# Kernel optimization log

Measured on AMD Instinct MI355X. Metric: run time of the kernel, lower is better.

## Reference

```python
import jax, jax.numpy as jnp
from jax import lax
import numpy as np

D_MODEL = 1024
BATCH = 4
SEQ = 4096
DEPTH = 4

GRID_W = 64
CTX_LEN = 256
HEAD_DIM = 64
N_HEADS = D_MODEL // HEAD_DIM
A_HEADS = 3 * N_HEADS // 8
A_KV = 2
B_HEADS = N_HEADS // 4
C_HEADS = N_HEADS - A_HEADS - B_HEADS
C_KV = 2
MIX_WIDTH = N_HEADS * HEAD_DIM
WINDOW = 128
A_BLOCK = 128
NA_KH = 8
NA_KW = 16
NA_QCOLS = 16
NA_SLAB = NA_QCOLS + NA_KW
C_BLOCK = 128
FFN_HIDDEN = ((8 * D_MODEL + 3 * 256 - 1) // (3 * 256)) * 256
ROPE_THETA = 10000.0
EPS = 1e-6
NEG_INF = -1e30
_IN_WIDTHS = (A_HEADS * HEAD_DIM, A_KV * HEAD_DIM, A_KV * HEAD_DIM,
              B_HEADS * HEAD_DIM, B_HEADS * HEAD_DIM, B_HEADS * HEAD_DIM,
              C_HEADS * HEAD_DIM, C_KV * HEAD_DIM, C_KV * HEAD_DIM)
IN_WIDTH = sum(_IN_WIDTHS)
IN_SPLIT_POINTS = tuple(int(v) for v in np.cumsum(_IN_WIDTHS)[:-1])


def rms_norm(x, g):
    xf = x.astype(jnp.float32)
    y = xf * lax.rsqrt(jnp.mean(xf * xf, axis=-1, keepdims=True) + EPS)
    return (y * g.astype(jnp.float32)).astype(x.dtype)


def modulate(h, shift, scale):
    return h * (1 + scale) + shift


def axial_rope_tables(L):
    t = jnp.arange(L, dtype=jnp.int32)
    row = (t // GRID_W).astype(jnp.float32)
    col = (t % GRID_W).astype(jnp.float32)
    n_freq = HEAD_DIM // 4
    inv = ROPE_THETA ** (-jnp.arange(n_freq, dtype=jnp.float32) / n_freq)
    ang = jnp.concatenate([row[:, None] * inv[None, :], col[:, None] * inv[None, :]], axis=-1)
    return jnp.cos(ang), jnp.sin(ang)


def apply_rope(x, cos, sin):
    half = HEAD_DIM // 2
    shape = (cos.shape[0],) + (1,) * (x.ndim - 3) + (half,)
    cos = cos.reshape(shape).astype(x.dtype)
    sin = sin.reshape(shape).astype(x.dtype)
    x1, x2 = x[..., :half], x[..., half:]
    return jnp.concatenate([x1 * cos - x2 * sin, x2 * cos + x1 * sin], axis=-1)


def split_mixer_inputs(proj, qk_g):
    B, L, _ = proj.shape
    hd = HEAD_DIM
    q_w, k_w, v_w, q_n, k_n, v_n, q_g, k_g, v_g = jnp.split(proj, IN_SPLIT_POINTS, axis=-1)
    q_w = rms_norm(q_w.reshape(B, L, A_KV, A_HEADS // A_KV, hd), qk_g[0])
    k_w = rms_norm(k_w.reshape(B, L, A_KV, hd), qk_g[1])
    v_w = v_w.reshape(B, L, A_KV, hd)
    q_n = rms_norm(q_n.reshape(B, L, B_HEADS, 1, hd), qk_g[2])
    k_n = rms_norm(k_n.reshape(B, L, B_HEADS, hd), qk_g[3])
    v_n = v_n.reshape(B, L, B_HEADS, hd)
    q_g = rms_norm(q_g.reshape(B, L, C_KV, C_HEADS // C_KV, hd), qk_g[4])
    k_g = rms_norm(k_g.reshape(B, L, C_KV, hd), qk_g[5])
    v_g = v_g.reshape(B, L, C_KV, hd)
    return q_w, k_w, v_w, q_n, k_n, v_n, q_g, k_g, v_g


def context_attention(q, k, v, sink=None):
    B, Lq, Hkv, G, dh = q.shape
    s = jnp.einsum('bqhgd,bkhd->bhgqk', q, k).astype(jnp.float32) * (dh ** -0.5)
    if sink is not None:
        s_sink = jnp.broadcast_to(sink.astype(jnp.float32).reshape(1, Hkv, G, 1, 1), s.shape[:-1] + (1,))
        s = jnp.concatenate([s, s_sink], axis=-1)
    p = jax.nn.softmax(s, axis=-1)[..., :k.shape[1]].astype(v.dtype)
    o = jnp.einsum('bhgqk,bkhd->bqhgd', p, v)
    return o.reshape(B, Lq, Hkv * G * dh)


def window_attention(q, k, v, kt, vt, sink):
    B, L, Hkv, G, dh = q.shape
    nb = L // A_BLOCK
    qb = q.reshape(B, nb, A_BLOCK, Hkv, G, dh)
    pad = ((0, 0), (A_BLOCK, A_BLOCK), (0, 0), (0, 0))
    kp = jnp.pad(k, pad).reshape(B, nb + 2, A_BLOCK, Hkv, dh)
    vp = jnp.pad(v, pad).reshape(B, nb + 2, A_BLOCK, Hkv, dh)
    kb = jnp.concatenate([kp[:, :-2], kp[:, 1:-1], kp[:, 2:]], axis=2)
    vb = jnp.concatenate([vp[:, :-2], vp[:, 1:-1], vp[:, 2:]], axis=2)
    qpos = jnp.arange(L).reshape(nb, A_BLOCK)
    kpos = jnp.arange(nb)[:, None] * A_BLOCK + jnp.arange(-A_BLOCK, 2 * A_BLOCK)[None, :]
    valid = ((kpos[:, None, :] >= 0) & (kpos[:, None, :] < L)
             & (jnp.abs(qpos[:, :, None] - kpos[:, None, :]) <= WINDOW))
    scale = dh ** -0.5
    s_loc = jnp.einsum('bnqhgd,bnkhd->bnhgqk', qb, kb).astype(jnp.float32) * scale
    s_loc = jnp.where(valid[None, :, None, None], s_loc, NEG_INF)
    s_ctx = jnp.einsum('bnqhgd,bkhd->bnhgqk', qb, kt).astype(jnp.float32) * scale
    s_sink = jnp.broadcast_to(sink.astype(jnp.float32).reshape(1, 1, Hkv, G, 1, 1), s_loc.shape[:-1] + (1,))
    p = jax.nn.softmax(jnp.concatenate([s_loc, s_ctx, s_sink], axis=-1), axis=-1).astype(v.dtype)
    n_loc = 3 * A_BLOCK
    n_ctx = kt.shape[1]
    o = (jnp.einsum('bnhgqk,bnkhd->bnqhgd', p[..., :n_loc], vb)
         + jnp.einsum('bnhgqk,bkhd->bnqhgd', p[..., n_loc:n_loc + n_ctx], vt))
    return o.reshape(B, L, Hkv * G * dh)


def neighbourhood_attention(q, k, v, kt, vt, rpb):
    B, L, H, _, dh = q.shape
    rows = L // GRID_W
    kh = min(NA_KH, rows)
    ncb = GRID_W // NA_QCOLS
    r = jnp.arange(rows)
    key_rows = jnp.clip(r - kh // 2, 0, rows - kh)[:, None] + jnp.arange(kh)[None, :]
    q_cols = jnp.arange(ncb)[:, None] * NA_QCOLS + jnp.arange(NA_QCOLS)[None, :]
    key_cols = (jnp.clip(jnp.arange(ncb) * NA_QCOLS - NA_KW // 2, 0, GRID_W - NA_SLAB)[:, None]
                + jnp.arange(NA_SLAB)[None, :])
    win_start = jnp.clip(q_cols - NA_KW // 2, 0, GRID_W - NA_KW)
    col_in = ((key_cols[:, None, :] >= win_start[:, :, None])
              & (key_cols[:, None, :] < win_start[:, :, None] + NA_KW))
    n_loc = kh * NA_SLAB
    valid = jnp.broadcast_to(col_in[:, :, None, :], (ncb, NA_QCOLS, kh, NA_SLAB)).reshape(ncb, NA_QCOLS, n_loc)
    idx_r = key_rows[:, None, :, None]
    idx_c = key_cols[None, :, None, :]
    k_nb = k.reshape(B, rows, GRID_W, H, dh)[:, idx_r, idx_c].reshape(B, rows, ncb, n_loc, H, dh)
    v_nb = v.reshape(B, rows, GRID_W, H, dh)[:, idx_r, idx_c].reshape(B, rows, ncb, n_loc, H, dh)
    qg = q.reshape(B, rows, ncb, NA_QCOLS, H, dh)
    dr = key_rows - r[:, None] + (NA_KH - 1)
    dc = jnp.clip(key_cols[:, None, :] - q_cols[:, :, None] + (NA_KW - 1), 0, 2 * NA_KW - 2)
    bias = rpb[:, dr[:, None, None, :, None], dc[None, :, :, None, :]]
    bias = jnp.transpose(bias.reshape(H, rows, ncb, NA_QCOLS, n_loc), (1, 2, 0, 3, 4)).astype(jnp.float32)
    scale = dh ** -0.5
    s_loc = jnp.einsum('brcqhd,brckhd->brchqk', qg, k_nb).astype(jnp.float32) * scale + bias[None]
    s_loc = jnp.where(valid[None, None, :, None], s_loc, NEG_INF)
    s_ctx = jnp.einsum('brcqhd,bkhd->brchqk', qg, kt).astype(jnp.float32) * scale
    p = jax.nn.softmax(jnp.concatenate([s_loc, s_ctx], axis=-1), axis=-1).astype(v.dtype)
    o = (jnp.einsum('brchqk,brckhd->brcqhd', p[..., :n_loc], v_nb)
         + jnp.einsum('brchqk,bkhd->brcqhd', p[..., n_loc:], vt))
    return o.reshape(B, L, H * dh)


def global_block_attention(q, k, v, kt, vt):
    B, L, Hkv, G, dh = q.shape
    nb = L // C_BLOCK
    qb = jnp.moveaxis(q.reshape(B, nb, C_BLOCK, Hkv, G, dh), 1, 0)
    k_all = jnp.concatenate([k, kt], axis=1)
    v_all = jnp.concatenate([v, vt], axis=1)
    scale = dh ** -0.5

    def block(q_blk):
        s = jnp.einsum('bqhgd,bkhd->bhgqk', q_blk, k_all).astype(jnp.float32) * scale
        p = jax.nn.softmax(s, axis=-1).astype(v_all.dtype)
        return jnp.einsum('bhgqk,bkhd->bqhgd', p, v_all)

    o = lax.map(block, qb)
    return jnp.moveaxis(o, 0, 1).reshape(B, L, Hkv * G * dh)


def swiglu(h, w_gate, w_up, w_down):
    return (jax.nn.silu(h @ w_gate) * (h @ w_up)) @ w_down


def trunk_layer(x, xt, silu_c, silu_ct, w_mod, b_mod, g_attn, g_ffn, w_in, qk_g, sink, rpb,
                w_out, w_gate, w_up, w_down, cos, sin, update_ctx):
    sh_a, sc_a, ga_a, sh_f, sc_f, ga_f = jnp.split((silu_c @ w_mod + b_mod)[:, None, :], 6, axis=-1)
    tsh_a, tsc_a, tga_a, tsh_f, tsc_f, tga_f = jnp.split(silu_ct @ w_mod + b_mod, 6, axis=-1)
    h = modulate(rms_norm(x, g_attn), sh_a, sc_a)
    ht = modulate(rms_norm(xt, g_attn), tsh_a, tsc_a)
    q_w, k_w, v_w, q_n, k_n, v_n, q_g, k_g, v_g = split_mixer_inputs(h @ w_in, qk_g)
    tq_w, tk_w, tv_w, tq_n, tk_n, tv_n, tq_g, tk_g, tv_g = split_mixer_inputs(ht @ w_in, qk_g)
    q_w, k_w = apply_rope(q_w, cos, sin), apply_rope(k_w, cos, sin)
    q_g, k_g = apply_rope(q_g, cos, sin), apply_rope(k_g, cos, sin)
    o = jnp.concatenate([window_attention(q_w, k_w, v_w, tk_w, tv_w, sink),
                         neighbourhood_attention(q_n, k_n, v_n, tk_n, tv_n, rpb),
                         global_block_attention(q_g, k_g, v_g, tk_g, tv_g)], axis=-1)
    x = x + ga_a * (o @ w_out)
    x = x + ga_f * swiglu(modulate(rms_norm(x, g_ffn), sh_f, sc_f), w_gate, w_up, w_down)
    if update_ctx:
        ot = jnp.concatenate([context_attention(tq_w, tk_w, tv_w, sink),
                              context_attention(tq_n, tk_n, tv_n),
                              context_attention(tq_g, tk_g, tv_g)], axis=-1)
        xt = xt + tga_a * (ot @ w_out)
        xt = xt + tga_f * swiglu(modulate(rms_norm(xt, g_ffn), tsh_f, tsc_f), w_gate, w_up, w_down)
    return x, xt


def setup_inputs(seed: int = 0) -> dict:
    key = jax.random.key(seed)
    ks = jax.random.split(key, 17)
    f32 = jnp.float32

    def nrm(k, shape, s):
        return jax.random.normal(k, shape, f32) * s

    return {
        'x': nrm(ks[0], (BATCH, SEQ, D_MODEL), 1.0),
# ... rest of the reference not shown
```

## Files before the change

kernel.hip:

```cpp
#include <hip/hip_runtime.h>
#include <hip/hip_cooperative_groups.h>
#include <cstdio>
namespace cg = cooperative_groups;

typedef unsigned short u16;
typedef __attribute__((ext_vector_type(8))) short bf16x8;
typedef __attribute__((ext_vector_type(16))) float f32x16;
typedef __attribute__((ext_vector_type(4))) float f32x4;
typedef __attribute__((ext_vector_type(2))) float f32x2;
typedef __attribute__((ext_vector_type(2))) __bf16 bf16x2_t;
#define DI __device__ __forceinline__
#define LAS __attribute__((address_space(3)))
#define MFMA32(a, b, c) __builtin_amdgcn_mfma_f32_32x32x16_bf16((a), (b), (c), 0, 0, 0)

constexpr int DM = 1024, NBATCH = 4, SEQL = 4096, CTXL = 256, LTOT = 4352;
constexpr int TLAT = NBATCH * SEQL, TCTX = NBATCH * CTXL, TTOT = TLAT + TCTX;
constexpr int NLAYER = 4, INW = 2048, FFN = 2816, GUW = 2 * FFN;
constexpr int LDK = DM, LDF = FFN;
constexpr int NTHR = 512;
constexpr int DYN_LDS = 131072 + 64;
constexpr float EPSV = 1e-6f;
constexpr float LOG2E = 1.4426950408889634f;

struct Params {
  const float *x, *c, *ctx, *c_ctx, *w_mod, *b_mod, *norm_attn, *norm_ffn, *w_in, *qk_norm, *sink, *rpb,
              *w_out, *w_gate, *w_up, *w_down;
  float* out;
  u16 *wt_in, *wt_out, *wt_gu, *wt_down, *H, *QKV, *O, *ACT;
  float *mod, *xctx, *rope, *bounds;
  unsigned* counters;
};

DI unsigned pack_bf16(float a, float b) {
  f32x2 v = {a, b};
  bf16x2_t r = __builtin_convertvector(v, bf16x2_t);
  return __builtin_bit_cast(unsigned, r);
}
DI u16 f2bf(float a) { return (u16)(pack_bf16(a, 0.f) & 0xffffu); }
DI int tidx() { int t = threadIdx.x; asm volatile("" : "+v"(t)); return t; }
DI int crow(int r, int h) { return (r & 3) + 8 * (r >> 2) + 4 * h; }

DI int grab(unsigned* ctr) {
  __shared__ int s_grab;
  if (threadIdx.x == 0) s_grab = (int)atomicAdd(ctr, 1u);
  __syncthreads();
  int v = s_grab;
  __syncthreads();
  return v;
}

DI void phase0(const Params& p, char* smem) {
  const int tid = tidx();
  constexpr int NWP = NLAYER * 2880 / 2, NMOD = NLAYER * 96, NROPE = 256, NBND = 1;
  const float* w_in_ = p.w_in; const float* w_out_ = p.w_out; const float* w_gate_ = p.w_gate;
  const float* w_up_ = p.w_up; const float* w_down_ = p.w_down;
  asm volatile("" : "+v"(w_in_), "+v"(w_out_), "+v"(w_gate_), "+v"(w_up_), "+v"(w_down_));
  for (int item = blockIdx.x; item < NWP + NMOD + NROPE + NBND; item += gridDim.x) {
    if (item < NWP) {
      const int half = tid >> 8, t = tid & 255;
      const int it2 = item * 2 + half;
      const int layer = it2 / 2880; int idx = it2 % 2880;
      const float* src; int N, k0, n0, Kd, up = 0, kind;
      u16* dst;
      if (idx < 512) { kind = 0; k0 = (idx >> 5) * 64; n0 = (idx & 31) * 64; src = w_in_ + (size_t)layer * DM * INW; N = INW; dst = p.wt_in + (size_t)layer * INW * DM; Kd = DM; }
      else if (idx < 768) { idx -= 512; kind = 0; k0 = (idx >> 4) * 64; n0 = (idx & 15) * 64; src = w_out_ + (size_t)layer * DM * DM; N = DM; dst = p.wt_out + (size_t)layer * DM * DM; Kd = DM; }
      else if (idx < 2176) { idx -= 768; up = idx >= 704; if (up) idx -= 704; kind = 1; k0 = (idx / 44) * 64; n0 = (idx % 44) * 64;
        src = (up ? w_up_ : w_gate_) + (size_t)layer * DM * FFN; N = FFN; dst = p.wt_gu + (size_t)layer * GUW * DM; Kd = DM; }
      else { idx -= 2176; kind = 0; k0 = (idx >> 4) * 64; n0 = (idx & 15) * 64; src = w_down_ + (size_t)layer * FFN * DM; N = DM; dst = p.wt_down + (size_t)layer * DM * FFN; Kd = FFN; }
      float* tile = (float*)(smem + half * 16640);
#pragma unroll
      for (int ps = 0; ps < 4; ++ps) {
        int kk = (t >> 4) + 16 * ps, nn = (t & 15) * 4;
        float4 v = *(const float4*)(src + (size_t)(k0 + kk) * N + n0 + nn);
        tile[kk * 65 + nn] = v.x; tile[kk * 65 + nn + 1] = v.y; tile[kk * 65 + nn + 2] = v.z; tile[kk * 65 + nn + 3] = v.w;
      }
      __syncthreads();
      {
        int n = t >> 2, kc = (t & 3) * 16;
        unsigned w[8];
#pragma unroll
        for (int j = 0; j < 8; ++j) w[j] = pack_bf16(tile[(kc + 2 * j) * 65 + n], tile[(kc + 2 * j + 1) * 65 + n]);
        int col = n0 + n;
        int row = kind ? ((col >> 7) * 256 + up * 128 + (col & 127)) : col;
        uint4* d = (uint4*)(dst + (size_t)row * Kd + k0 + kc);
        d[0] = make_uint4(w[0], w[1], w[2], w[3]);
        d[1] = make_uint4(w[4], w[5], w[6], w[7]);
      }
      __syncthreads();
    } else if (item < NWP + NMOD) {
      int it = item - NWP, layer = it / 96, cg0 = (it % 96) * 64;
      float* sc = (float*)smem;
      float* red = sc + 5 * 1024;
      for (int e = tid; e < 5 * 1024; e += NTHR) {
        int mb = e >> 10, k = e & 1023;
        float v = (mb < 4) ? p.c[mb * 1024 + k] : p.c_ctx[k];
        sc[e] = v / (1.f + __expf(-v));
      }
      __syncthreads();
      int col = cg0 + (tid & 63), kq = tid >> 6;
      const float* w = p.w_mod + (size_t)layer * DM * 6144 + col;
      float a0 = 0, a1 = 0, a2 = 0, a3 = 0, a4 = 0;
#pragma unroll 8
      for (int k = kq * 128; k < kq * 128 + 128; ++k) {
        float wv = w[(size_t)k * 6144];
        a0 += sc[k] * wv; a1 += sc[1024 + k] * wv; a2 += sc[2048 + k] * wv; a3 += sc[3072 + k] * wv; a4 += sc[4096 + k] * wv;
      }
      int c64 = tid & 63;
      red[(kq * 5 + 0) * 64 + c64] = a0; red[(kq * 5 + 1) * 64 + c64] = a1; red[(kq * 5 + 2) * 64 + c64] = a2;
      red[(kq * 5 + 3) * 64 + c64] = a3; red[(kq * 5 + 4) * 64 + c64] = a4;
      __syncthreads();
      for (int e = tid; e < 5 * 64; e += NTHR) {
        int mb = e >> 6, cc = e & 63;
        float s = 0.f;
#pragma unroll
        for (int q = 0; q < 8; ++q) s += red[(q * 5 + mb) * 64 + cc];
        p.mod[((size_t)layer * 5 + mb) * 6144 + cg0 + cc] = s + p.b_mod[layer * 6144 + cg0 + cc];
      }
      __syncthreads();
    } else if (item >= NWP + NMOD + NROPE) {
      unsigned* mx = (unsigned*)smem;
      for (int e = tid; e < NLAYER * 10; e += NTHR) mx[e] = 0u;
      __syncthreads();
      for (int e = tid; e < NLAYER * 6 * 64; e += NTHR) atomicMax(&mx[(e / 384) * 10 + (e % 384) / 64], __float_as_uint(fabsf(p.qk_norm[e])));
      for (int e = tid; e < NLAYER * 4 * 465; e += NTHR) atomicMax(&mx[(e / 1860) * 10 + 6 + (e % 1860) / 465], __float_as_uint(fabsf(p.rpb[e])));
      __syncthreads();
      if (tid < NLAYER * 8) {
        int l = tid >> 3, j = tid & 7; float v = 0.f;
        if (j < 3) v = 0.125f * LOG2E * 64.f * 1.02f * __uint_as_float(mx[l * 10 + 2 * j]) * __uint_as_float(mx[l * 10 + 2 * j + 1]);
        else if (j >= 4) v = LOG2E * __uint_as_float(mx[l * 10 + 6 + (j - 4)]);
        p.bounds[tid] = v;
      }
      __syncthreads();
    } else {
      int e = (item - NWP - NMOD) * NTHR + tid;
      int t = e >> 5, pi = e & 31;
      float pos = (pi < 16) ? (float)(t >> 6) : (float)(t & 63);
      float inv = exp2f(-(float)(pi & 15) * (13.287712379549449f / 16.0f));
      float ang = pos * inv;
      p.rope[2 * e] = __cosf(ang);
      p.rope[2 * e + 1] = __sinf(ang);
    }
  }
}

DI const float* xrow_src(const Params& p, int layer, int t) {
  const float* a = p.x; const float* b = p.out; const float* c = p.ctx; const float* d = p.xctx;
  asm volatile("" : "+v"(a), "+v"(b), "+v"(c), "+v"(d));
  if (t < TLAT) return (layer == 0 ? a : b) + (size_t)t * DM;
  return (layer == 0 ? c : d) + (size_t)(t - TLAT) * DM;
}
DI float* xrow_dst(const Params& p, int t) {
  float* b = p.out; float* d = p.xctx;
  asm volatile("" : "+v"(b), "+v"(d));
  if (t < TLAT) return b + (size_t)t * DM;
  return d + (size_t)(t - TLAT) * DM;
}
DI int mb_of(int t) { return t < TLAT ? (t >> 12) : 4; }

DI void norm_row(const Params& p, int layer, int which, int t, int lane) {
  const float* g = (which ? p.norm_ffn : p.norm_attn) + layer * DM;
  const float* xr = which ? (const float*)xrow_dst(p, t) : xrow_src(p, layer, t);
  const float* md = p.mod + ((size_t)layer * 5 + mb_of(t)) * 6144 + (which ? 3 * 1024 : 0);
  float4 v[4];
  float ss = 0.f;
#pragma unroll
  for (int j = 0; j < 4; ++j) {
    v[j] = *(const float4*)(xr + lane * 4 + 256 * j);
    ss += v[j].x * v[j].x + v[j].y * v[j].y + v[j].z * v[j].z + v[j].w * v[j].w;
  }
#pragma unroll
  for (int o = 32; o >= 1; o >>= 1) ss += __shfl_xor(ss, o);
  float r = rsqrtf(ss * (1.f / 1024.f) + EPSV);
#pragma unroll
  for (int j = 0; j < 4; ++j) {
    int col = lane * 4 + 256 * j;
    float4 gg = *(const float4*)(g + col);
    float4 sh = *(const float4*)(md + col);
    float4 sc = *(const float4*)(md + 1024 + col);
    float o0 = v[j].x * r * gg.x * (1.f + sc.x) + sh.x;
    float o1 = v[j].y * r * gg.y * (1.f + sc.y) + sh.y;
    float o2 = v[j].z * r * gg.z * (1.f + sc.z) + sh.z;
    float o3 = v[j].w * r * gg.w * (1.f + sc.w) + sh.w;
    *(uint2*)(p.H + (size_t)t * LDK + col) = make_uint2(pack_bf16(o0, o1), pack_bf16(o2, o3));
  }
}
template <int R>
DI void norm_rows(const Params& p, int layer, int which, int t0, int tstep, int lane) {
  const float* g = (which ? p.norm_ffn : p.norm_attn) + layer * DM;
  const float* md = p.mod + ((size_t)layer * 5 + mb_of(t0)) * 6144 + (which ? 3 * 1024 : 0);
  float4 v[R][4];
  float ss[R];
#pragma unroll
  for (int r = 0; r < R; ++r) {
    const float* xr = which ? (const float*)xrow_dst(p, t0 + r * tstep) : xrow_src(p, layer, t0 + r * tstep);
#pragma unroll
    for (int j = 0; j < 4; ++j) v[r][j] = *(const float4*)(xr + lane * 4 + 256 * j);
  }
#pragma unroll
  for (int r = 0; r < R; ++r) {
    ss[r] = 0.f;
#pragma unroll
    for (int j = 0; j < 4; ++j) ss[r] += v[r][j].x * v[r][j].x + v[r][j].y * v[r][j].y + v[r][j].z * v[r][j].z + v[r][j].w * v[r][j].w;
  }
#pragma unroll
  for (int o = 32; o >= 1; o >>= 1)
#pragma unroll
    for (int r = 0; r < R; ++r) ss[r] += __shfl_xor(ss[r], o);
#pragma unroll
  for (int r = 0; r < R; ++r) ss[r] = rsqrtf(ss[r] * (1.f / 1024.f) + EPSV);
#pragma unroll
  for (int j = 0; j < 4; ++j) {
    int col = lane * 4 + 256 * j;
    float4 gg = *(const float4*)(g + col);
    float4 sh = *(const float4*)(md + col);
    float4 sc = *(const float4*)(md + 1024 + col);
    float m0 = gg.x * (1.f + sc.x), m1 = gg.y * (1.f + sc.y), m2 = gg.z * (1.f + sc.z), m3 = gg.w * (1.f + sc.w);
#pragma unroll
    for (int r = 0; r < R; ++r)
      *(uint2*)(p.H + (size_t)(t0 + r * tstep) * LDK + col) =
          make_uint2(pack_bf16(v[r][j].x * ss[r] * m0 + sh.x, v[r][j].y * ss[r] * m1 + sh.y), pack_bf16(v[r][j].z * ss[r] * m2 + sh.z, v[r][j].w * ss[r] * m3 + sh.w));
  }
}
DI void norm_static(const Params& p, int layer, int which, int row0, int row1) {
  const int tid = tidx(), lane = tid & 63, wid = tid >> 6;
  for (int t = row0 + blockIdx.x * 8 + wid; t < row1; t += gridDim.x * 8) norm_row(p, layer, which, t, lane);
}
DI void norm_dyn(const Params& p, int layer, int which, int row0, int row1, unsigned* ctr) {
  const int tid = tidx(), lane = tid & 63, wid = tid >> 6;
  const int nchunk = (row1 - row0) >> 5;
  while (true) {
    int ch = grab(ctr);
    if (ch >= nchunk) break;
    norm_rows<4>(p, layer, which, row0 + ch * 32 + wid, 8, lane);
  }
}

namespace pg8 {
typedef unsigned short bf16_t;
constexpr int BM = 256, BK = 64, HALF = 128, HTB = HALF * BK * 2, STAGE_BYTES = 8 * HTB, NXCD = 8, WGM = 8;
DI int lds_byte(int r, int c) { const int st = (r >> 4) * 2 + (c >> 5), rr = r & 15, cc = c & 31, ob = rr * 64 + cc * 2; return st * 1024 + (ob ^ (((ob >> 9) & 1) << 5)); }
DI void stage_rc(int b, int& R, int& C) { const int st = b / 1024, sb = b % 1024, swz = sb ^ (((sb >> 9) & 1) << 5); R = (st >> 1) * 16 + swz / 64; C = (st & 1) * 32 + (swz % 64) / 2; }
// ... 93 lines not shown
      PG8_LDB(B1, 1, 1); PG8_STAGE(PG8_SB(1, 0), b3, voffB);
      PG8_BAR; PG8_WAIT_L(0); PG8_MMA(0, 1, At, B1); PG8_BAR;
      PG8_LDA(At, 1, 1); PG8_STAGE(PG8_SA(1, 0), a3, voffA);
      PG8_BAR; PG8_WAIT_L(0); PG8_MMA(1, 0, At, B0); PG8_BAR; PG8_SCHED;
      PG8_STAGE(PG8_SB(1, 1), b3 + hstepB, voffB);
      PG8_WAIT_V(6); PG8_BAR; PG8_MMA(1, 1, At, B1); PG8_BAR;
    }
    E(acc, cur, wr, wc, fr, fq);
    if (!has_next) break;
#pragma unroll
    for (int a = 0; a < 2; ++a)
#pragma unroll
      for (int b = 0; b < 2; ++b)
#pragma unroll
        for (int m = 0; m < 4; ++m)
#pragma unroll
          for (int n = 0; n < 2; ++n) acc[a][b][m][n] = (f32x4){0.f, 0.f, 0.f, 0.f};
    cur = nxt; cA = nA; cB = nB; ++ui;
  }
  PG8_WAIT_V(0);
  if (wr == 0) PG8_BAR;
  PG8_BAR;
#undef PG8_SA
#undef PG8_SB
#undef PG8_STAGE
#undef PG8_LDA
#undef PG8_LDB
#undef PG8_MMA
#undef PG8_WAIT_V
#undef PG8_WAIT_L
#undef PG8_BAR
#undef PG8_SCHED
}

struct EpiRes {
  static constexpr int BMAP = 0;
  const float* src; float* dst; const float* gate;
  DI void operator()(const f32x4 (&acc)[2][2][4][2], const Unit& u, int wr, int wc, int fr, int fq) const {
    asm volatile("" ::: "memory");
    const int row0 = u.pm * BM + wr * 64 + fr, col0 = u.pn * BM + wc * 32 + 4 * fq;
    f32x4 gv[2][2];
#pragma unroll
    for (int bj = 0; bj < 2; ++bj)
#pragma unroll
      for (int n = 0; n < 2; ++n) gv[bj][n] = *(const f32x4*)(gate + col0 + bj * HALF + n * 16);
#pragma unroll
    for (int ai = 0; ai < 2; ++ai)
#pragma unroll
      for (int m = 0; m < 4; ++m) {
        const size_t ro = (size_t)(row0 + ai * HALF + m * 16) * DM + col0;
#pragma unroll
        for (int bj = 0; bj < 2; ++bj)
#pragma unroll
          for (int n = 0; n < 2; ++n) {
            f32x4 s = *(const f32x4*)(src + ro + bj * HALF + n * 16);
            *(f32x4*)(dst + ro + bj * HALF + n * 16) = s + gv[bj][n] * acc[ai][bj][m][n];
          }
      }
  }
};
struct EpiGU {
  static constexpr int BMAP = 1;
  u16* act;
  DI void operator()(const f32x4 (&acc)[2][2][4][2], const Unit& u, int wr, int wc, int fr, int fq) const {
    asm volatile("" ::: "memory");
    const int row0 = u.pm * BM + wr * 64 + fr, col0 = u.pn * HALF + wc * 32 + 8 * fq;
#pragma unroll
    for (int ai = 0; ai < 2; ++ai)
#pragma unroll
      for (int m = 0; m < 4; ++m) {
        float a[8];
#pragma unroll
        for (int n = 0; n < 2; ++n)
#pragma unroll
          for (int e = 0; e < 4; ++e) {
            float gte = acc[ai][0][m][n][e], up = acc[ai][1][m][n][e];
            a[n * 4 + e] = gte * __builtin_amdgcn_rcpf(1.f + __builtin_amdgcn_exp2f(-gte * LOG2E)) * up;
          }
        *(uint4*)(act + (size_t)(row0 + ai * HALF + m * 16) * FFN + col0) =
            make_uint4(pack_bf16(a[0], a[1]), pack_bf16(a[2], a[3]), pack_bf16(a[4], a[5]), pack_bf16(a[6], a[7]));
      }
  }
};
struct EpiQKV {
  static constexpr int BMAP = 2;
  u16* qkv; const float* qkn; const float* rope; int rowbase;
  DI void operator()(const f32x4 (&acc)[2][2][4][2], const Unit& u, int wr, int wc, int fr, int fq) const {
    asm volatile("" ::: "memory");
    const int chunk = u.pn * 4 + wc;
    const bool isV = (chunk == 8 || chunk == 9 || (chunk >= 18 && chunk <= 21) || chunk >= 30);
    int gi = 0;
    if (chunk < 6) gi = 0; else if (chunk < 8) gi = 1; else if (chunk < 14) gi = 2; else if (chunk < 18) gi = 3;
    else if (chunk < 28) gi = 4; else gi = 5;
    const bool ropeT = (gi == 0 || gi == 1 || gi == 4 || gi == 5) && rowbase == 0;
    const float* gam = qkn + gi * 64;
    const float qs = (gi == 0 || gi == 2 || gi == 4) ? 0.125f * LOG2E : 1.f;
    f32x4 g4[2][2];
#pragma unroll
    for (int bj = 0; bj < 2; ++bj)
#pragma unroll
      for (int n = 0; n < 2; ++n) g4[bj][n] = *(const f32x4*)(gam + 32 * bj + 8 * fq + 4 * n);
#pragma unroll
    for (int ai = 0; ai < 2; ++ai)
#pragma unroll
      for (int m = 0; m < 4; ++m) {
        const int t = u.pm * BM + ai * HALF + wr * 64 + m * 16 + fr;
        int b, pos;
        if (rowbase == 0) { b = t >> 12; pos = t & 4095; } else { b = t >> 8; pos = 4096 + (t & 255); }
        u16* base = qkv + (size_t)(b * 32 + chunk) * LTOT * 64;
        if (isV) {
#pragma unroll
          for (int bj = 0; bj < 2; ++bj)
#pragma unroll
            for (int n = 0; n < 2; ++n)
#pragma unroll
              for (int e = 0; e < 4; ++e) {
                int d = 32 * bj + 8 * fq + 4 * n + e;
                base[(size_t)d * LTOT + pos] = f2bf(acc[ai][bj][m][n][e]);
              }
        } else {
          float ss = 0.f;
#pragma unroll
          for (int bj = 0; bj < 2; ++bj)
#pragma unroll
            for (int n = 0; n < 2; ++n)
#pragma unroll
              for (int e = 0; e < 4; ++e) ss += acc[ai][bj][m][n][e] * acc[ai][bj][m][n][e];
          ss += __shfl_xor(ss, 16);
          ss += __shfl_xor(ss, 32);
          const float rinv = rsqrtf(ss * (1.f / 64.f) + EPSV);
          float o1[8], o2[8];
#pragma unroll
          for (int n = 0; n < 2; ++n) {
            f32x4 cs0 = (f32x4){1.f, 0.f, 1.f, 0.f}, cs1 = cs0;
            if (ropeT) { const float* rp = rope + (size_t)pos * 64 + 2 * (8 * fq + 4 * n); cs0 = *(const f32x4*)rp; cs1 = *(const f32x4*)(rp + 4); }
#pragma unroll
            for (int e = 0; e < 4; ++e) {
              float x1 = acc[ai][0][m][n][e] * (rinv * qs) * g4[0][n][e];
              float x2 = acc[ai][1][m][n][e] * (rinv * qs) * g4[1][n][e];
              float c = (e < 2) ? cs0[2 * e] : cs1[2 * (e - 2)], s = (e < 2) ? cs0[2 * e + 1] : cs1[2 * (e - 2) + 1];
              o1[n * 4 + e] = x1 * c - x2 * s;
              o2[n * 4 + e] = x2 * c + x1 * s;
            }
          }
          u16* dst = base + (size_t)pos * 64 + 8 * fq;
          *(uint4*)(dst) = make_uint4(pack_bf16(o1[0], o1[1]), pack_bf16(o1[2], o1[3]), pack_bf16(o1[4], o1[5]), pack_bf16(o1[6], o1[7]));
          *(uint4*)(dst + 32) = make_uint4(pack_bf16(o2[0], o2[1]), pack_bf16(o2[2], o2[3]), pack_bf16(o2[4], o2[5]), pack_bf16(o2[6], o2[7]));
        }
      }
  }
};
}

constexpr int KROW = 144, VROW = 136;
constexpr int KT_B = 64 * KROW, VT_B = 64 * VROW, KV_B = KT_B + VT_B;
constexpr int RPB_OFF = 2 * KV_B;
constexpr int NAT_C = 384, NAT_B = 256, NAT_A = 384, NAT_LAT = NAT_C + NAT_B + NAT_A, NAT_CTX = 64;

DI void attn_item(const Params& p, int layer, int item, char* smem) {
  const int tid = tidx(), lane = tid & 63, wid = tid >> 6, l32 = lane & 31, h = lane >> 5;
  int mode, b, hh, qb;
  if (item < NAT_C) { mode = 0; b = item / 96; int rem = item % 96; hh = rem >> 4; qb = rem & 15; }
  else if (item < NAT_C + NAT_B) { int it = item - NAT_C; mode = 1; b = it >> 6; hh = (it & 63) >> 4; qb = it & 15; }
  else if (item < NAT_LAT) { int it = item - NAT_C - NAT_B; mode = 2; b = it / 96; int rem = it % 96; hh = rem >> 4; qb = rem & 15; }
  else { int it = item - NAT_LAT; mode = 3; b = it >> 4; hh = it & 15; qb = 0; }

  int qchunk, kchunk, vchunk, head16, t0 = 0, t1 = 0, qpos0 = qb * 256;
  bool hasSink = false; float sinkv = 0.f;
  int maskmode = 0;
  if (mode == 0) { qchunk = 22 + hh; kchunk = 28 + hh / 3; vchunk = 30 + hh / 3; head16 = 10 + hh; t0 = 0; t1 = 64; }
  else if (mode == 1) {
    qchunk = 10 + hh; kchunk = 14 + hh; vchunk = 18 + hh; head16 = 6 + hh; maskmode = 1;
    t0 = min(max(4 * qb - 4, 0), 56); t1 = min(max(4 * qb + 3 - 4, 0), 56) + 8;
  } else if (mode == 2) {
    qchunk = hh; kchunk = 6 + hh / 3; vchunk = 8 + hh / 3; head16 = hh; maskmode = 2;
    t0 = max(0, 4 * qb - 2); t1 = min(64, 4 * qb + 6); hasSink = true; sinkv = p.sink[layer * 6 + hh];
  } else {
    head16 = hh; qpos0 = 4096;
    if (hh < 6) { qchunk = hh; kchunk = 6 + hh / 3; vchunk = 8 + hh / 3; hasSink = true; sinkv = p.sink[layer * 6 + hh]; }
    else if (hh < 10) { int hb = hh - 6; qchunk = 10 + hb; kchunk = 14 + hb; vchunk = 18 + hb; }
    else { int hc = hh - 10; qchunk = 22 + hc; kchunk = 28 + hc / 3; vchunk = 30 + hc / 3; }
  }
  const int n_it = 4 + (t1 - t0);
  const u16* Qb = p.QKV + (size_t)(b * 32 + qchunk) * LTOT * 64;
  const u16* Kb = p.QKV + (size_t)(b * 32 + kchunk) * LTOT * 64;
  const u16* Vb = p.QKV + (size_t)(b * 32 + vchunk) * LTOT * 64;
  float* s_rpb = (float*)(smem + RPB_OFF);
  if (mode == 1) {
    const float* rp = p.rpb + (size_t)(layer * 4 + hh) * 465;
    for (int e = tid; e < 465; e += NTHR) s_rpb[e] = rp[e] * LOG2E;
  }

  const int qpos = qpos0 + wid * 32 + l32;
  bf16x8 qf[4];
#pragma unroll
  for (int s = 0; s < 4; ++s) qf[s] = *(const bf16x8*)(Qb + (size_t)qpos * 64 + s * 16 + h * 8);

  f32x16 o0, o1;
#pragma unroll
  for (int r = 0; r < 16; ++r) { o0[r] = 0.f; o1[r] = 0.f; }
  const int btype = (mode == 3) ? (hh < 6 ? 0 : (hh < 10 ? 1 : 2)) : (mode == 0 ? 2 : (mode == 1 ? 1 : 0));
  float m_fix = p.bounds[layer * 8 + btype];
  if (mode == 1) m_fix += p.bounds[layer * 8 + 4 + hh];
  f32x16 cinit, lacc;
#pragma unroll
  for (int r = 0; r < 16; ++r) { cinit[r] = -m_fix; lacc[r] = 0.f; }
  const bf16x8 ones = {(short)0x3F80, (short)0x3F80, (short)0x3F80, (short)0x3F80, (short)0x3F80, (short)0x3F80, (short)0x3F80, (short)0x3F80};

  const int lr = tid >> 3, lc = tid & 7;
  uint4 ka0, va0, kb0, vb0;
#define TILE_OF(it) ((it) < 4 ? 64 + (it) : t0 + (it) - 4)
#define AGLOAD(K0, V0, tile)                                                           \
  {                                                                                    \
    K0 = *(const uint4*)(Kb + (size_t)((tile) * 64 + lr) * 64 + lc * 8);               \
    V0 = *(const uint4*)(Vb + (size_t)(lr) * LTOT + (tile) * 64 + lc * 8);             \
  }
#define ASWRITE(K0, V0, buf)                                                           \
  {                                                                                    \
    *(uint4*)(smem + (buf) * KV_B + (lr) * KROW + lc * 16) = K0;                       \
    char* vd = smem + (buf) * KV_B + KT_B + (lr) * VROW + lc * 16;                     \
    *(uint2*)(vd) = make_uint2(V0.x, V0.y);                                            \
    *(uint2*)(vd + 8) = make_uint2(V0.z, V0.w);                                        \
  }

  const int tq = qb * 256 + wid * 32 + l32;
  auto compute = [&](const int bufsel, const int tile) {
    bool skip = false;
    if (tile < 64) {
      if (maskmode == 1) {
        int qr = (qb * 256 + wid * 32) >> 6;
        int krw = min(max(qr - 4, 0), 56);
        skip = (tile < krw) || (tile >= krw + 8);
      } else if (maskmode == 2) {
        int q0w = qb * 256 + wid * 32, tk0 = tile * 64;
        skip = (tk0 > q0w + 31 + 128) || (tk0 + 63 < q0w - 128);
      }
    }
    if (!skip) {
      const char* sK = smem + bufsel * KV_B;
      const char* sV = sK + KT_B;
      f32x16 S[2];
      __builtin_amdgcn_s_setprio(1);
#pragma unroll
      for (int kt = 0; kt < 2; ++kt) {
#pragma unroll
        for (int s = 0; s < 4; ++s) {
          bf16x8 kf = *(const bf16x8*)(sK + (kt * 32 + l32) * KROW + s * 32 + h * 16);
          S[kt] = MFMA32(kf, qf[s], s == 0 ? cinit : S[kt]);
        }
      }
      __builtin_amdgcn_s_setprio(0);
      if (tile < 64 && maskmode == 1) {
        int qr = tq >> 6, qc = tq & 63;
        int ws = min(max(qc - 8, 0), 48);
        int dr = tile - qr + 7;
#pragma unroll
        for (int kt = 0; kt < 2; ++kt)
#pragma unroll
          for (int r = 0; r < 16; ++r) {
            int kc = kt * 32 + crow(r, h);
            bool ok = (unsigned)(kc - ws) < 16u;
            int bi = ok ? (dr * 31 + kc - qc + 15) : 0;
            float bv = s_rpb[bi];
            S[kt][r] = ok ? (S[kt][r] + bv) : -INFINITY;
          }
      } else if (tile < 64 && maskmode == 2) {
#pragma unroll
        for (int kt = 0; kt < 2; ++kt)
#pragma unroll
          for (int r = 0; r < 16; ++r) {
            int tk = tile * 64 + kt * 32 + crow(r, h);
            int dd = tq - tk;
            bool ok = (dd <= 128) && (dd >= -128);
            S[kt][r] = ok ? S[kt][r] : -INFINITY;
          }
      }
#pragma unroll
      for (int r = 0; r < 16; ++r) {
        S[0][r] = __builtin_amdgcn_exp2f(S[0][r]);
        S[1][r] = __builtin_amdgcn_exp2f(S[1][r]);
      }
#pragma unroll
      for (int kt = 0; kt < 2; ++kt)
#pragma unroll
        for (int s2 = 0; s2 < 2; ++s2) {
          uint4 pw;
          pw.x = pack_bf16(S[kt][8 * s2 + 0], S[kt][8 * s2 + 1]);
          pw.y = pack_bf16(S[kt][8 * s2 + 2], S[kt][8 * s2 + 3]);
          pw.z = pack_bf16(S[kt][8 * s2 + 4], S[kt][8 * s2 + 5]);
          pw.w = pack_bf16(S[kt][8 * s2 + 6], S[kt][8 * s2 + 7]);
          bf16x8 pf = __builtin_bit_cast(bf16x8, pw);
          int koff = (kt * 32 + 16 * s2 + 4 * h) * 2;
          {
            uint2 va = *(const uint2*)(sV + l32 * VROW + koff);
            uint2 vb = *(const uint2*)(sV + l32 * VROW + koff + 16);
            bf16x8 vf = __builtin_bit_cast(bf16x8, make_uint4(va.x, va.y, vb.x, vb.y));
            o0 = MFMA32(vf, pf, o0);
            lacc = MFMA32(ones, pf, lacc);
          }
          {
            uint2 va = *(const uint2*)(sV + (32 + l32) * VROW + koff);
            uint2 vb = *(const uint2*)(sV + (32 + l32) * VROW + koff + 16);
            bf16x8 vf = __builtin_bit_cast(bf16x8, make_uint4(va.x, va.y, vb.x, vb.y));
            o1 = MFMA32(vf, pf, o1);
          }
        }
    }
  };

  AGLOAD(ka0, va0, TILE_OF(0));
  if (n_it > 1) { AGLOAD(kb0, vb0, TILE_OF(1)); }
  ASWRITE(ka0, va0, 0);
  if (n_it > 2) { AGLOAD(ka0, va0, TILE_OF(2)); }
  __syncthreads();
  for (int it = 0; it < n_it; it += 2) {
    if (it + 1 < n_it) { ASWRITE(kb0, vb0, 1); }
    if (it + 3 < n_it) { AGLOAD(kb0, vb0, TILE_OF(it + 3)); }
    __builtin_amdgcn_sched_barrier(0);
    compute(0, TILE_OF(it));
    __syncthreads();
    if (it + 1 < n_it) {
      if (it + 2 < n_it) { ASWRITE(ka0, va0, 0); }
      if (it + 4 < n_it) { AGLOAD(ka0, va0, TILE_OF(it + 4)); }
      __builtin_amdgcn_sched_barrier(0);
      compute(1, TILE_OF(it + 1));
      __syncthreads();
    }
  }
#undef AGLOAD
#undef ASWRITE
#undef TILE_OF

  float l_tot = lacc[0];
  if (hasSink) l_tot += __builtin_amdgcn_exp2f(sinkv * LOG2E - m_fix);
  float inv = 1.f / l_tot;
  int T = (mode == 3) ? (TLAT + b * 256 + (qpos - 4096)) : (b * 4096 + qpos);
  u16* od = p.O + (size_t)T * LDK + head16 * 64;
#pragma unroll
  for (int g = 0; g < 4; ++g) {
    int d0 = 8 * g + 4 * h;
    *(uint2*)(od + d0) = make_uint2(pack_bf16(o0[4 * g] * inv, o0[4 * g + 1] * inv), pack_bf16(o0[4 * g + 2] * inv, o0[4 * g + 3] * inv));
    *(uint2*)(od + 32 + d0) = make_uint2(pack_bf16(o1[4 * g] * inv, o1[4 * g + 1] * inv), pack_bf16(o1[4 * g + 2] * inv, o1[4 * g + 3] * inv));
  }
}

DI void run_gphase(const Params& p, int g, char* smem, int coff = 0) {
  using namespace pg8;
  LAS unsigned char* lds = (LAS unsigned char*)smem;
  const int layer = (g - 1) / 7, ph = (g - 1) % 7 + 1;
  const bool hasc = (g + 1 <= 23);
  const int cl = g / 7;
  const int bid = blockIdx.x, nb = gridDim.x;
  const float* xin_lat; const float* xin_ctx; float* xo_lat = p.out; float* xo_ctx = p.xctx;
  { const float* a_ = p.x; const float* c_ = p.ctx; asm volatile("" : "+s"(a_), "+s"(c_));
    float* b_ = p.out; float* d_ = p.xctx; asm volatile("" : "+s"(b_), "+s"(d_));
    xin_lat = (layer == 0) ? a_ : (const float*)b_; xin_ctx = (cl == 0) ? c_ : (const float*)d_; xo_lat = b_; xo_ctx = d_; }
  switch (ph) {
    case 1: {
      if (hasc) {
        OneUnit S; S.u.pm = bid & 3; S.u.pn = bid >> 2; S.valid = bid < 32;
        EpiQKV E; E.qkv = p.QKV; E.qkn = p.qk_norm + cl * 6 * 64; E.rope = p.rope; E.rowbase = TLAT;
        gemm_phase(lds, Gemm{p.H + (size_t)TLAT * LDK, p.wt_in + (size_t)cl * INW * LDK, DM}, S, E);
      }
      norm_dyn(p, layer, 0, 0, TLAT, &p.counters[32 + g + coff]);
    } break;
    case 2: {
      TileOrder S; S.init(64, 8, nb, bid, 0);
      EpiQKV E; E.qkv = p.QKV; E.qkn = p.qk_norm + layer * 6 * 64; E.rope = p.rope; E.rowbase = 0;
      gemm_phase(lds, Gemm{p.H, p.wt_in + (size_t)layer * INW * LDK, DM}, S, E);
      if (hasc)
        for (int i = bid; i < NAT_CTX; i += nb) attn_item(p, cl, NAT_LAT + i, smem);
    } break;
    case 3: {
      const int nctx = hasc ? 16 : 0;
      for (int it = grab(&p.counters[g + coff]); it < NAT_LAT + nctx; it = grab(&p.counters[g + coff])) {
        if (it < NAT_C) attn_item(p, layer, it, smem);
        else if (it < NAT_C + nctx) {
          int j = it - NAT_C;
          OneUnit S; S.u.pm = j & 3; S.u.pn = j >> 2; S.valid = true;
          EpiRes E; E.src = xin_ctx; E.dst = xo_ctx; E.gate = p.mod + ((size_t)cl * 5 + 4) * 6144 + 2 * 1024;
          gemm_phase(lds, Gemm{p.O + (size_t)TLAT * LDK, p.wt_out + (size_t)cl * DM * LDK, DM}, S, E);
        } else attn_item(p, layer, it - nctx, smem);
      }
    } break;
    case 4: {
      TileOrder S; S.init(64, 4, nb, bid, 0);
      Unit u0;
      for (int i = 0; S.next(i, u0); ++i) {
        OneUnit S1; S1.u = u0; S1.valid = true;
        EpiRes E; E.src = xin_lat; E.dst = xo_lat; E.gate = p.mod + ((size_t)layer * 5 + (u0.pm >> 4)) * 6144 + 2 * 1024;
        gemm_phase(lds, Gemm{p.O, p.wt_out + (size_t)layer * DM * LDK, DM}, S1, E);
      }
      if (hasc) norm_static(p, cl, 1, TLAT, TTOT);
    } break;
    case 5: {
      if (hasc) {
        OneUnit S; S.u.pm = bid & 3; S.u.pn = bid >> 2; S.valid = bid < 88;
        EpiGU E; E.act = p.ACT + (size_t)TLAT * LDF;
        gemm_phase(lds, Gemm{p.H + (size_t)TLAT * LDK, p.wt_gu + (size_t)cl * GUW * LDK, DM}, S, E);
      }
      norm_dyn(p, layer, 1, 0, TLAT, &p.counters[32 + g + coff]);
    } break;
    case 6: {
      if (hasc) {
        int j = (nb == 256) ? bid - 240 : bid;
        OneUnit S; S.u.pm = j & 3; S.u.pn = (j >> 2) & 3; S.valid = (j >= 0 && j < 16);
        EpiRes E; E.src = xo_ctx; E.dst = xo_ctx; E.gate = p.mod + ((size_t)cl * 5 + 4) * 6144 + 5 * 1024;
        gemm_phase(lds, Gemm{p.ACT + (size_t)TLAT * LDF, p.wt_down + (size_t)cl * DM * LDF, FFN}, S, E);
      }
      TileOrder S; S.init(64, 22, nb, bid, (hasc && nb == 256) ? 1 : 0);
      EpiGU E; E.act = p.ACT;
      gemm_phase(lds, Gemm{p.H, p.wt_gu + (size_t)layer * GUW * LDK, DM}, S, E);
    } break;
    case 7: {
      TileOrder S; S.init(64, 4, nb, bid, 0);
      Unit u0;
      for (int i = 0; S.next(i, u0); ++i) {
        OneUnit S1; S1.u = u0; S1.valid = true;
        EpiRes E; E.src = xo_lat; E.dst = xo_lat; E.gate = p.mod + ((size_t)layer * 5 + (u0.pm >> 4)) * 6144 + 5 * 1024;
        gemm_phase(lds, Gemm{p.ACT, p.wt_down + (size_t)layer * DM * LDF, FFN}, S1, E);
      }
      if (hasc) norm_static(p, cl, 0, TLAT, TTOT);
    } break;
  }
}

#define XB_XCNT(j)  (256  + 64 * (j))
#define XB_XSUB(j)  (1280 + 64 * (j))
#define XB_XGEN(j)  (2304 + 64 * (j))
#define XB_TOP      3328
#define XB_TOPGEN   3392
#define XCD_BAR_WORDS 3456
#define LAS __attribute__((address_space(3)))
DI unsigned xb_ld(unsigned* p) { return __hip_atomic_load(p, __ATOMIC_RELAXED, __HIP_MEMORY_SCOPE_AGENT); }
DI unsigned xb_add(unsigned* p, unsigned v) { return __hip_atomic_fetch_add(p, v, __ATOMIC_RELAXED, __HIP_MEMORY_SCOPE_AGENT); }
DI unsigned xb_xcc_id() { return (unsigned)__builtin_amdgcn_s_getreg((3 << 11) | 20) & 0xFu; }
struct XcdBarrier { unsigned* bar; unsigned x; volatile LAS unsigned* st; };
DI XcdBarrier xcd_barrier_post(unsigned* bar, volatile LAS unsigned* st) {
  XcdBarrier b; b.bar = bar; b.x = xb_xcc_id(); b.st = st;
  if (threadIdx.x == 0) (void)xb_add(&bar[XB_XCNT(b.x)], 1u);
  return b;
}
DI void xcd_barrier_complete(unsigned* bar, unsigned x, unsigned& nloc, unsigned& nx) {
  const unsigned G = gridDim.x;
  unsigned sum, cnt, mine;
  for (;;) {
    sum = 0u; cnt = 0u; mine = 0u;
#pragma unroll
    for (unsigned j = 0; j < 16; ++j) { const unsigned c = xb_ld(&bar[XB_XCNT(j)]); sum += c; cnt += (c > 0u) ? 1u : 0u; mine = (j == x) ? c : mine; }
    if (sum == G) break;
    __builtin_amdgcn_s_sleep(1);
  }
  nloc = mine > 0u ? mine : 1u; nx = cnt > 0u ? cnt : 1u;
}
DI void xcd_barrier(const XcdBarrier& b) {
  asm volatile("s_waitcnt vmcnt(0)" ::: "memory");
// ... 94 lines not shown
```

Before: 3.044 ms.

## Prefetch weight-conversion tiles and re-layout V in LDS for single 16-byte reads

The weight fp32-to-bf16 transpose loop now software-pipelines its global loads, fetching the next item's tile into registers while the current tile is written through LDS. Separately, the attention V tile is stored in LDS with an interleaved layout and a wider row pitch, so each MFMA operand fragment is fetched with one 16-byte LDS read instead of two 8-byte reads. The prefetch doubles the register footprint for the loaded data, and the wider V row pitch uses slightly more LDS.

```diff
diff --git a/kernel.hip b/kernel.hip
--- a/kernel.hip
+++ b/kernel.hip
@@ -55,24 +55,35 @@
   const float* w_in_ = p.w_in; const float* w_out_ = p.w_out; const float* w_gate_ = p.w_gate;
   const float* w_up_ = p.w_up; const float* w_down_ = p.w_down;
   asm volatile("" : "+v"(w_in_), "+v"(w_out_), "+v"(w_gate_), "+v"(w_up_), "+v"(w_down_));
-  for (int item = blockIdx.x; item < NWP + NMOD + NROPE + NBND; item += gridDim.x) {
-    if (item < NWP) {
-      const int half = tid >> 8, t = tid & 255;
-      const int it2 = item * 2 + half;
-      const int layer = it2 / 2880; int idx = it2 % 2880;
-      const float* src; int N, k0, n0, Kd, up = 0, kind;
-      u16* dst;
-      if (idx < 512) { kind = 0; k0 = (idx >> 5) * 64; n0 = (idx & 31) * 64; src = w_in_ + (size_t)layer * DM * INW; N = INW; dst = p.wt_in + (size_t)layer * INW * DM; Kd = DM; }
-      else if (idx < 768) { idx -= 512; kind = 0; k0 = (idx >> 4) * 64; n0 = (idx & 15) * 64; src = w_out_ + (size_t)layer * DM * DM; N = DM; dst = p.wt_out + (size_t)layer * DM * DM; Kd = DM; }
-      else if (idx < 2176) { idx -= 768; up = idx >= 704; if (up) idx -= 704; kind = 1; k0 = (idx / 44) * 64; n0 = (idx % 44) * 64;
-        src = (up ? w_up_ : w_gate_) + (size_t)layer * DM * FFN; N = FFN; dst = p.wt_gu + (size_t)layer * GUW * DM; Kd = DM; }
-      else { idx -= 2176; kind = 0; k0 = (idx >> 4) * 64; n0 = (idx & 15) * 64; src = w_down_ + (size_t)layer * FFN * DM; N = DM; dst = p.wt_down + (size_t)layer * DM * FFN; Kd = FFN; }
-      float* tile = (float*)(smem + half * 16640);
+  {
+    const int half = tid >> 8, t = tid & 255;
+    float* tile = (float*)(smem + half * 16640);
+    const float* src; int N, k0, n0, Kd, up, kind; u16* dst;
+    const float* nsrc = nullptr; int nN = 0, nk0 = 0, nn0 = 0, nKd = 0, nup = 0, nkind = 0; u16* ndst = nullptr;
+    float4 cur[4], nxt[4];
+#define WDECODE(item_, src_, N_, k0_, n0_, Kd_, up_, kind_, dst_)                                                              \
+    {                                                                                                                          \
+      const int it2_ = (item_) * 2 + half; const int layer_ = it2_ / 2880; int idx_ = it2_ % 2880; up_ = 0;                    \
+      if (idx_ < 512) { kind_ = 0; k0_ = (idx_ >> 5) * 64; n0_ = (idx_ & 31) * 64; src_ = w_in_ + (size_t)layer_ * DM * INW; N_ = INW; dst_ = p.wt_in + (size_t)layer_ * INW * DM; Kd_ = DM; } \
+      else if (idx_ < 768) { idx_ -= 512; kind_ = 0; k0_ = (idx_ >> 4) * 64; n0_ = (idx_ & 15) * 64; src_ = w_out_ + (size_t)layer_ * DM * DM; N_ = DM; dst_ = p.wt_out + (size_t)layer_ * DM * DM; Kd_ = DM; } \
+      else if (idx_ < 2176) { idx_ -= 768; up_ = idx_ >= 704; if (up_) idx_ -= 704; kind_ = 1; k0_ = (idx_ / 44) * 64; n0_ = (idx_ % 44) * 64; \
+        src_ = (up_ ? w_up_ : w_gate_) + (size_t)layer_ * DM * FFN; N_ = FFN; dst_ = p.wt_gu + (size_t)layer_ * GUW * DM; Kd_ = DM; } \
+      else { idx_ -= 2176; kind_ = 0; k0_ = (idx_ >> 4) * 64; n0_ = (idx_ & 15) * 64; src_ = w_down_ + (size_t)layer_ * FFN * DM; N_ = DM; dst_ = p.wt_down + (size_t)layer_ * DM * FFN; Kd_ = FFN; } \
+    }
+#define WLOAD(v_, src_, N_, k0_, n0_)                                                                                          \
+    _Pragma("unroll") for (int ps = 0; ps < 4; ++ps) {                                                                         \
+      int kk = (t >> 4) + 16 * ps, nn = (t & 15) * 4;                                                                          \
+      v_[ps] = *(const float4*)(src_ + (size_t)(k0_ + kk) * N_ + n0_ + nn);                                                    \
+    }
+    int item = blockIdx.x;
+    if (item < NWP) { WDECODE(item, src, N, k0, n0, Kd, up, kind, dst); WLOAD(cur, src, N, k0, n0); }
+    for (; item < NWP; item += gridDim.x) {
+      const int nitem = item + gridDim.x;
+      if (nitem < NWP) { WDECODE(nitem, nsrc, nN, nk0, nn0, nKd, nup, nkind, ndst); WLOAD(nxt, nsrc, nN, nk0, nn0); }
 #pragma unroll
       for (int ps = 0; ps < 4; ++ps) {
         int kk = (t >> 4) + 16 * ps, nn = (t & 15) * 4;
-        float4 v = *(const float4*)(src + (size_t)(k0 + kk) * N + n0 + nn);
-        tile[kk * 65 + nn] = v.x; tile[kk * 65 + nn + 1] = v.y; tile[kk * 65 + nn + 2] = v.z; tile[kk * 65 + nn + 3] = v.w;
+        tile[kk * 65 + nn] = cur[ps].x; tile[kk * 65 + nn + 1] = cur[ps].y; tile[kk * 65 + nn + 2] = cur[ps].z; tile[kk * 65 + nn + 3] = cur[ps].w;
       }
       __syncthreads();
       {
@@ -87,6 +98,15 @@
         d[1] = make_uint4(w[4], w[5], w[6], w[7]);
       }
       __syncthreads();
+#pragma unroll
+      for (int ps = 0; ps < 4; ++ps) cur[ps] = nxt[ps];
+      src = nsrc; N = nN; k0 = nk0; n0 = nn0; Kd = nKd; up = nup; kind = nkind; dst = ndst;
+    }
+#undef WDECODE
+#undef WLOAD
+  }
+  for (int item = NWP + blockIdx.x; item < NWP + NMOD + NROPE + NBND; item += gridDim.x) {
+    if (false) {
     } else if (item < NWP + NMOD) {
       int it = item - NWP, layer = it / 96, cg0 = (it % 96) * 64;
       float* sc = (float*)smem;
@@ -486,7 +506,7 @@
 };
 }
 
-constexpr int KROW = 144, VROW = 136;
+constexpr int KROW = 144, VROW = 144;
 constexpr int KT_B = 64 * KROW, VT_B = 64 * VROW, KV_B = KT_B + VT_B;
 constexpr int RPB_OFF = 2 * KV_B;
 constexpr int NAT_C = 384, NAT_B = 256, NAT_A = 384, NAT_LAT = NAT_C + NAT_B + NAT_A, NAT_CTX = 64;
@@ -552,9 +572,11 @@
 #define ASWRITE(K0, V0, buf)                                                           \
   {                                                                                    \
     *(uint4*)(smem + (buf) * KV_B + (lr) * KROW + lc * 16) = K0;                       \
-    char* vd = smem + (buf) * KV_B + KT_B + (lr) * VROW + lc * 16;                     \
+      \
+                       \
+    char* vd = smem + (buf) * KV_B + KT_B + (lr) * VROW + (16 * (lc >> 1) + 4 * (lc & 1)) * 2; \
     *(uint2*)(vd) = make_uint2(V0.x, V0.y);                                            \
-    *(uint2*)(vd + 8) = make_uint2(V0.z, V0.w);                                        \
+    *(uint2*)(vd + 16) = make_uint2(V0.z, V0.w);                                       \
   }
 
   const int tq = qb * 256 + wid * 32 + l32;
@@ -624,18 +646,14 @@
           pw.z = pack_bf16(S[kt][8 * s2 + 4], S[kt][8 * s2 + 5]);
           pw.w = pack_bf16(S[kt][8 * s2 + 6], S[kt][8 * s2 + 7]);
           bf16x8 pf = __builtin_bit_cast(bf16x8, pw);
-          int koff = (kt * 32 + 16 * s2 + 4 * h) * 2;
+          const int koff = (kt * 32 + 16 * s2 + 8 * h) * 2;
           {
-            uint2 va = *(const uint2*)(sV + l32 * VROW + koff);
-            uint2 vb = *(const uint2*)(sV + l32 * VROW + koff + 16);
-            bf16x8 vf = __builtin_bit_cast(bf16x8, make_uint4(va.x, va.y, vb.x, vb.y));
+            bf16x8 vf = *(const bf16x8*)(sV + l32 * VROW + koff);
             o0 = MFMA32(vf, pf, o0);
             lacc = MFMA32(ones, pf, lacc);
           }
           {
-            uint2 va = *(const uint2*)(sV + (32 + l32) * VROW + koff);
-            uint2 vb = *(const uint2*)(sV + (32 + l32) * VROW + koff + 16);
-            bf16x8 vf = __builtin_bit_cast(bf16x8, make_uint4(va.x, va.y, vb.x, vb.y));
+            bf16x8 vf = *(const bf16x8*)(sV + (32 + l32) * VROW + koff);
             o1 = MFMA32(vf, pf, o1);
           }
         }
```

Measured after the change: 2.972 ms. 1.02x faster.
